# Performance work log

Measured on AMD Instinct MI355X. Metric: run time of the kernel, lower is better.

Reference implementation:

```python
"""Two-layer hybrid decoder trunk (YOCO-style dual path).

Layer 0 (mixer A): DSA-style sparse attention. A lightweight token indexer scores every
causal key, each query keeps the top k = min(256, SEQ/4) keys, and attention runs over
the gathered keys only.
After layer 0 a single shared K/V (keys, values, MoBA block means) is produced from the
residual stream.
Layer 1 (mixer B): MoBA-style block-sparse attention over that shared K/V. Each query
keeps the top-3 fully-past blocks of 256 plus its own block, causal inside its own block.
Both mixers use QK-RMSNorm and a SiLU gate path of branch width. They share one
T5-style relative-position bias table.

Inputs : x (BATCH, SEQ, D_MODEL) float32 plus the parameters built in setup_inputs().
Output : (BATCH, SEQ, D_MODEL)
"""
import math
import jax, jax.numpy as jnp
from jax import lax
import numpy as np

D_MODEL = 1024
BATCH = 16
SEQ = 2048
DEPTH = 2

N_HEADS = 16
HEAD_DIM = D_MODEL // N_HEADS
N_KV_HEADS = 4
GROUP = N_HEADS // N_KV_HEADS
ATTN_WIDTH = N_HEADS * HEAD_DIM
KV_WIDTH = N_KV_HEADS * HEAD_DIM
IDX_HEADS = 8
IDX_DIM = 64
DSA_TOPK_MAX = 256
MOBA_BLOCK = 256
MOBA_TOPK = 3
REL_BUCKETS = 32
REL_MAX_DIST = 128
EPS = 1e-6
N_A_LAYERS = max(1, DEPTH // 2)
N_B_LAYERS = DEPTH - N_A_LAYERS
QBLK_A = 64
QBLK_B = 16
A_PARTS = [ATTN_WIDTH, KV_WIDTH, KV_WIDTH, ATTN_WIDTH, IDX_HEADS * IDX_DIM, IDX_HEADS, IDX_DIM]
A_COLS = sum(A_PARTS)
A_SPLITS = list(np.cumsum(A_PARTS)[:-1])


def rmsnorm(x, g):
    xf = x.astype(jnp.float32)
    y = xf * lax.rsqrt(jnp.mean(xf * xf, axis=-1, keepdims=True) + EPS)
    return (y * g.astype(jnp.float32)).astype(x.dtype)


def rel_bucket(dist):
    """T5 unidirectional bucket of causal distance t - s (int32)."""
    n = jnp.maximum(dist, 0)
    max_exact = REL_BUCKETS // 2
    nf = jnp.maximum(n, 1).astype(jnp.float32)
    large = max_exact + (jnp.log(nf / max_exact) / math.log(REL_MAX_DIST / max_exact)
                         * (REL_BUCKETS - max_exact)).astype(jnp.int32)
    large = jnp.minimum(large, REL_BUCKETS - 1)
    return jnp.where(n < max_exact, n, large)


def dsa_layer(x, norm_g, w_in, qn_g, kn_g, w_out, rel_bias):
    B, T, _ = x.shape
    h = rmsnorm(x, norm_g)
    q, k, v, gate, iq, iw, ik = jnp.split(h @ w_in, A_SPLITS, axis=-1)
    q = rmsnorm(q.reshape(B, T, N_KV_HEADS, GROUP, HEAD_DIM), qn_g)
    k = rmsnorm(k.reshape(B, T, N_KV_HEADS, HEAD_DIM), kn_g)
    v = v.reshape(B, T, N_KV_HEADS, HEAD_DIM)
    iq = iq.reshape(B, T, IDX_HEADS, IDX_DIM)
    iw = iw * IDX_HEADS ** -0.5
    topk = min(DSA_TOPK_MAX, T // 4)
    nblk = T // QBLK_A
    spos = jnp.arange(T)
    bidx = jnp.arange(B)[:, None, None]

    def block(i):
        t0 = i * QBLK_A
        qb = lax.dynamic_slice_in_dim(q, t0, QBLK_A, axis=1)
        iqb = lax.dynamic_slice_in_dim(iq, t0, QBLK_A, axis=1)
        iwb = lax.dynamic_slice_in_dim(iw, t0, QBLK_A, axis=1)
        tpos = t0 + jnp.arange(QBLK_A)
        causal = spos[None, :] <= tpos[:, None]
        isc = jnp.einsum('bqhd,bsd->bqhs', iqb, ik) * IDX_DIM ** -0.5
        iscore = jnp.einsum('bqh,bqhs->bqs', iwb, jax.nn.relu(isc)).astype(jnp.float32)
        iscore = jnp.where(causal[None], iscore, -jnp.inf)
        _, sel = lax.top_k(iscore, topk)
        valid = sel <= tpos[None, :, None]
        ks = k[bidx, sel]
        vs = v[bidx, sel]
        logits = jnp.einsum('bqgjd,bqkgd->bqgjk', qb, ks).astype(jnp.float32) * HEAD_DIM ** -0.5
        bias = rel_bias[rel_bucket(tpos[None, :, None] - sel)]
        bias = bias.reshape(B, QBLK_A, topk, N_KV_HEADS, GROUP).transpose(0, 1, 3, 4, 2)
        logits = jnp.where(valid[:, :, None, None, :], logits + bias.astype(jnp.float32), -jnp.inf)
        p = jax.nn.softmax(logits, axis=-1).astype(vs.dtype)
        o = jnp.einsum('bqgjk,bqkgd->bqgjd', p, vs)
        return o.reshape(B, QBLK_A, ATTN_WIDTH)

    o = lax.map(block, jnp.arange(nblk))
    o = o.transpose(1, 0, 2, 3).reshape(B, T, ATTN_WIDTH)
    return x + (o * jax.nn.silu(gate)) @ w_out


def shared_kv(x, norm_g, w_kv, kn_g):
    """Shared K/V for all mixer-B layers, as block-major keys/values and block means."""
    B, T, _ = x.shape
    h = rmsnorm(x, norm_g)
    k, v = jnp.split(h @ w_kv, 2, axis=-1)
    k = rmsnorm(k.reshape(B, T, N_KV_HEADS, HEAD_DIM), kn_g)
    v = v.reshape(B, T, N_KV_HEADS, HEAD_DIM)
    nb = -(-T // MOBA_BLOCK)
    pad = nb * MOBA_BLOCK - T
    kp = jnp.pad(k, ((0, 0), (0, pad), (0, 0), (0, 0)))
    vp = jnp.pad(v, ((0, 0), (0, pad), (0, 0), (0, 0)))
    kb = kp.reshape(B, nb, MOBA_BLOCK, N_KV_HEADS, HEAD_DIM).transpose(0, 3, 1, 2, 4)
    vb = vp.reshape(B, nb, MOBA_BLOCK, N_KV_HEADS, HEAD_DIM).transpose(0, 3, 1, 2, 4)
    counts = jnp.minimum(T - jnp.arange(nb) * MOBA_BLOCK, MOBA_BLOCK).astype(kb.dtype)
    kmean = kb.sum(axis=3) / counts[None, None, :, None]
    return kb, vb, kmean


def moba_layer(x, norm_g, w_in, qn_g, w_out, rel_bias, kb, vb, kmean):
    B, T, _ = x.shape
    h = rmsnorm(x, norm_g)
    q, gate = jnp.split(h @ w_in, 2, axis=-1)
    q = rmsnorm(q.reshape(B, T, N_KV_HEADS, GROUP, HEAD_DIM), qn_g)
    nb = kb.shape[2]
    nsel = min(MOBA_TOPK, nb - 1)
    bias_g = rel_bias.reshape(REL_BUCKETS, N_KV_HEADS, GROUP).transpose(1, 0, 2)
    r = jnp.arange(MOBA_BLOCK)
    bidx = jnp.arange(B)[:, None, None, None]
    gidx = jnp.arange(N_KV_HEADS)[None, None, :, None]
    nblk = T // QBLK_B

    def block(i):
        t0 = i * QBLK_B
        own = t0 // MOBA_BLOCK
        qb = lax.dynamic_slice_in_dim(q, t0, QBLK_B, axis=1)
        tpos = t0 + jnp.arange(QBLK_B)
        own_blk = jnp.full((B, QBLK_B, N_KV_HEADS, 1), own, dtype=jnp.int32)
        own_ok = jnp.ones((B, QBLK_B, N_KV_HEADS, 1), dtype=bool)
        if nsel > 0:
            gs = jnp.einsum('bqgjd,bgnd->bqgn', qb, kmean).astype(jnp.float32)
            gs = jnp.where(jnp.arange(nb) < own, gs, -jnp.inf)
            gv, sel = lax.top_k(gs, nsel)
            blocks = jnp.concatenate([sel.astype(jnp.int32), own_blk], axis=-1)
            ok = jnp.concatenate([jnp.isfinite(gv), own_ok], axis=-1)
        else:
            blocks, ok = own_blk, own_ok
        S = blocks.shape[-1]
        ks = kb[bidx, gidx, blocks]
        vs = vb[bidx, gidx, blocks]
        kpos = blocks[..., None] * MOBA_BLOCK + r
        mask = ok[..., None] & (kpos <= tpos[None, :, None, None, None])
        logits = jnp.einsum('bqgjd,bqgsrd->bqgjsr', qb, ks).astype(jnp.float32) * HEAD_DIM ** -0.5
        bucket = rel_bucket(tpos[None, :, None, None, None] - kpos)
        bias = bias_g[gidx[..., None], bucket]
        bias = jnp.moveaxis(bias, -1, 3).astype(jnp.float32)
        logits = jnp.where(mask[:, :, :, None], logits + bias, -jnp.inf)
        logits = logits.reshape(B, QBLK_B, N_KV_HEADS, GROUP, S * MOBA_BLOCK)
        p = jax.nn.softmax(logits, axis=-1).astype(vs.dtype)
        p = p.reshape(B, QBLK_B, N_KV_HEADS, GROUP, S, MOBA_BLOCK)
        o = jnp.einsum('bqgjsr,bqgsrd->bqgjd', p, vs)
        return o.reshape(B, QBLK_B, ATTN_WIDTH)

    o = lax.map(block, jnp.arange(nblk))
    o = o.transpose(1, 0, 2, 3).reshape(B, T, ATTN_WIDTH)
    return x + (o * jax.nn.silu(gate)) @ w_out


def setup_inputs(seed: int = 0) -> dict:
    key = jax.random.key(seed)
    ks = jax.random.split(key, 16)
    f32 = jnp.float32

    def nrm(k, shape, scale):
        return jax.random.normal(k, shape, f32) * scale

    def gain(k, shape):
        return 1.0 + 0.02 * jax.random.normal(k, shape, f32)

    return {
        "x": jax.random.normal(ks[0], (BATCH, SEQ, D_MODEL), f32),
        "norm_a_g": gain(ks[1], (N_A_LAYERS, D_MODEL)),
        "w_in_a": nrm(ks[2], (N_A_LAYERS, D_MODEL, A_COLS), D_MODEL ** -0.5),
        "qn_a_g": gain(ks[3], (N_A_LAYERS, HEAD_DIM)),
        "kn_a_g": gain(ks[4], (N_A_LAYERS, HEAD_DIM)),
        "w_out_a": nrm(ks[5], (N_A_LAYERS, ATTN_WIDTH, D_MODEL), ATTN_WIDTH ** -0.5),
        "rel_bias": nrm(ks[6], (REL_BUCKETS, N_HEADS), 0.5),
        "norm_kv_g": gain(ks[7], (D_MODEL,)),
        "w_kv": nrm(ks[8], (D_MODEL, 2 * KV_WIDTH), D_MODEL ** -0.5),
        "kn_b_g": gain(ks[9], (HEAD_DIM,)),
        "norm_b_g": gain(ks[10], (N_B_LAYERS, D_MODEL)),
        "w_in_b": nrm(ks[11], (N_B_LAYERS, D_MODEL, 2 * ATTN_WIDTH), D_MODEL ** -0.5),
        "qn_b_g": gain(ks[12], (N_B_LAYERS, HEAD_DIM)),
        "w_out_b": nrm(ks[13], (N_B_LAYERS, ATTN_WIDTH, D_MODEL), ATTN_WIDTH ** -0.5),
    }


def reference(x, norm_a_g, w_in_a, qn_a_g, kn_a_g, w_out_a, rel_bias, norm_kv_g, w_kv,
              kn_b_g, norm_b_g, w_in_b, qn_b_g, w_out_b):
    h = x
    kb = vb = kmean = None
    for layer in range(DEPTH):
        if layer < N_A_LAYERS:
            h = dsa_layer(h, norm_a_g[layer], w_in_a[layer], qn_a_g[layer], kn_a_g[layer],
                          w_out_a[layer], rel_bias)
            if layer == N_A_LAYERS - 1:
                kb, vb, kmean = shared_kv(h, norm_kv_g, w_kv, kn_b_g)
        else:
            j = layer - N_A_LAYERS
            h = moba_layer(h, norm_b_g[j], w_in_b[j], qn_b_g[j], w_out_b[j], rel_bias,
                           kb, vb, kmean)
    return h
```

## Files before the change

### kernel.hip

```cpp
#include <hip/hip_runtime.h>
#include <hip/hip_cooperative_groups.h>
#include <cstdio>
#include <cstdint>
__device__ __forceinline__ int lane_id_hw() { unsigned z = 0u; asm volatile("" : "+v"(z)); return (int)__builtin_amdgcn_mbcnt_hi(~0u, __builtin_amdgcn_mbcnt_lo(~0u, z)); }
namespace pg8 {
#define PG8_LAS __attribute__((address_space(3)))
typedef unsigned short bf16_t;
typedef short bf16x8 __attribute__((ext_vector_type(8)));
typedef float f32x4 __attribute__((ext_vector_type(4)));
typedef unsigned u32x4 __attribute__((ext_vector_type(4)));
constexpr int BM = 256, BK = 64, HALF = 128, HTB = HALF * BK * 2  , STAGE_BYTES = 8 * HTB, NXCD = 8, WGM = 8;

__host__ __device__ __forceinline__ int lds_byte(int r, int c) { const int st = (r >> 4) * 2 + (c >> 5), rr = r & 15, cc = c & 31, ob = rr * 64 + cc * 2; return st * 1024 + (ob ^ (((ob >> 9) & 1) << 5)); }
__host__ __device__ __forceinline__ void stage_rc(int b, int& R, int& C) { const int st = b / 1024, sb = b % 1024, swz = sb ^ (((sb >> 9) & 1) << 5); R = (st >> 1) * 16 + swz / 64; C = (st & 1) * 32 + (swz % 64) / 2; }
__host__ __device__ __forceinline__ int perm32(int rho) { const int n = rho >> 4, i = rho & 15; return 8 * (i >> 2) + 4 * n + (i & 3); }

struct Unit { int pm, pn; };
struct Gemm { const bf16_t* A; const bf16_t* Bt; int M, N, K; };

struct StaticOrder {
    int nM, nN, nwg, G, c;
    __host__ __device__ void init(int M, int N, int G_, int c_) { nM = M / BM; nN = N / BM; nwg = nM * nN; G = G_; c = c_; }
    __host__ __device__ bool next(int i, Unit& u) const {
        const long L = (long)i * G + c; if (L >= nwg) return false;
// ... 194 lines not shown
#define XB_XGEN(j)  (2304 + 64 * (j))
#define XB_TOP      3328
#define XB_TOPGEN   3392
#define XCD_BAR_WORDS 3456
#define XB_SPIN_CAP (1u << 18)

__device__ __forceinline__ unsigned xb_ld(unsigned* p)              { return __hip_atomic_load(p, __ATOMIC_RELAXED, __HIP_MEMORY_SCOPE_AGENT); }
__device__ __forceinline__ unsigned xb_add(unsigned* p, unsigned v) { return __hip_atomic_fetch_add(p, v, __ATOMIC_RELAXED, __HIP_MEMORY_SCOPE_AGENT); }
__device__ __forceinline__ unsigned xb_xcc_id() { return (unsigned)__builtin_amdgcn_s_getreg((3 << 11) | 20) & 0xFu; }
#define XB_SPIN(cond, bar) do { unsigned _sp = 0; while (cond) { __builtin_amdgcn_s_sleep(1); \
    if ((++_sp & 255u) == 0u) { if (xb_ld(&(bar)[XB_TMO])) break; if (_sp > XB_SPIN_CAP) { atomicAdd(&(bar)[XB_TMO], 1u); break; } } } } while (0)

struct XcdBarrier {
    unsigned* bar; unsigned x; unsigned total;
    volatile LAS unsigned* st;
};

__device__ __forceinline__ XcdBarrier xcd_barrier_post(unsigned* bar, volatile LAS unsigned* st, bool lead_, unsigned total_) {
    XcdBarrier b; b.bar = bar; b.x = xb_xcc_id(); b.st = st; b.total = total_;
    if (lead_) (void)xb_add(&bar[XB_XCNT(b.x)], 1u);
    return b;
}
__device__ __forceinline__ void xcd_barrier_complete(unsigned* bar, unsigned x, unsigned& nloc, unsigned& nx, unsigned G) {
    unsigned sum, cnt, mine, sp = 0u;
    for (;;) {
        sum = 0u; cnt = 0u; mine = 0u;
#pragma unroll
        for (unsigned j = 0; j < 16; ++j) { const unsigned c = xb_ld(&bar[XB_XCNT(j)]); sum += c; cnt += (c > 0u) ? 1u : 0u; mine = (j == x) ? c : mine; }
        if (sum == G) break;
        __builtin_amdgcn_s_sleep(1);
        if ((++sp & 255u) == 0u) { if (xb_ld(&bar[XB_TMO])) break; if (sp > XB_SPIN_CAP) { atomicAdd(&bar[XB_TMO], 1u); break; } }
    }
    nloc = mine > 0u ? mine : 1u; nx = cnt > 0u ? cnt : 1u;
}

__device__ __forceinline__ void xcd_barrier(const XcdBarrier& b, bool lead_) {
    asm volatile("s_waitcnt vmcnt(0)" ::: "memory");
    __syncthreads();
    if (lead_) {
        unsigned* bar = b.bar;
        __builtin_amdgcn_s_waitcnt(0);
        unsigned nloc = b.st[0], nx = b.st[1];
        if (nloc == 0u) { xcd_barrier_complete(bar, b.x, nloc, nx, b.total); b.st[0] = nloc; b.st[1] = nx; }
        const unsigned old = xb_add(&bar[XB_XSUB(b.x)], 1u);
        const unsigned gen = old / nloc;
        if (old + 1u == (gen + 1u) * nloc) {
            __builtin_amdgcn_fence(__ATOMIC_RELEASE, "agent");
            asm volatile("s_waitcnt vmcnt(0)" ::: "memory");
            if (nx > 1u) {
            const unsigned og = xb_add(&bar[XB_TOP], 1u);
            const unsigned tg = og / nx;
            if (og + 1u == (tg + 1u) * nx) xb_add(&bar[XB_TOPGEN], 1u);
            else XB_SPIN(xb_ld(&bar[XB_TOPGEN]) == tg, bar);
            }
            if (nx == 1u) (void)__hip_atomic_fetch_add(&bar[XB_XGEN(b.x)], 1u, __ATOMIC_RELAXED, __HIP_MEMORY_SCOPE_AGENT);
            __builtin_amdgcn_fence(__ATOMIC_ACQUIRE, "agent");
            if (nx > 1u) xb_add(&bar[XB_XGEN(b.x)], 1u);
            asm volatile("s_waitcnt vmcnt(0)" ::: "memory");
        } else {
            XB_SPIN(xb_ld(&bar[XB_XGEN(b.x)]) == gen, bar);
            __builtin_amdgcn_fence(__ATOMIC_ACQUIRE, "agent");
            asm volatile("s_waitcnt vmcnt(0)" ::: "memory");
        }
    }
    __syncthreads();
}

DI int slot_of(int gc) { const int u = gc & 255; return (gc & ~255) + 128 * ((u >> 5) & 1) + 32 * (u >> 6) + 16 * ((u >> 2) & 1) + 4 * ((u >> 3) & 3) + (u & 3); }

typedef pg8::f32x4 accq;
DI int pi32(int r) { return (r & ~12) | ((r & 4) << 1) | ((r & 8) >> 1); }
DI size_t kv_tile_elem(int row) { return (size_t)(row >> 5) * 16384; }
DI bf16* k_piece(bf16* KV, int row, int g, int bj, int fq) {
  return KV + kv_tile_elem(row) + (size_t)(((g * 4 + 2 * bj + (fq >> 1)) * 64 + (fq & 1) * 32 + pi32(row & 31)) * 8);
}
struct OrderR : pg8::StaticOrder {
  const float* rv; unsigned ldsb; int wv; mutable int k;
  DI void a_ready(const pg8::Unit& u) const {
    if (wv == 0) { const float* src = rv + (size_t)u.pm * 256 + lane_id_hw() * 4; unsigned keep; const unsigned dst = (unsigned)__builtin_amdgcn_readfirstlane((int)(ldsb + (unsigned)(k & 1) * 1024u));
      asm volatile("s_mov_b32 %0, m0\n\ts_mov_b32 m0, %2\n\ts_nop 0\n\tglobal_load_lds_dwordx4 %1, off\n\ts_mov_b32 m0, %0\n\ts_nop 0" : "=&s"(keep) : "v"(src), "s"(dst) : "memory"); }
    ++k;
  }
};
DI void load_gain(float (&gv)[2][2][4], const float* g, int fq, float sc) {
#pragma unroll
  for (int bj = 0; bj < 2; ++bj)
#pragma unroll
    for (int n = 0; n < 2; ++n)
#pragma unroll
      for (int e = 0; e < 4; ++e) gv[bj][n][e] = g[32 * bj + 8 * fq + 4 * n + e] * sc;
}
template <int ACT  > DI void plain_store(const accq (&acc)[2][2][4][2], int ai, int m, float sc, bf16* dst) {
#pragma unroll
  for (int bj = 0; bj < 2; ++bj) {
    float v[8];
#pragma unroll
    for (int n = 0; n < 2; ++n)
#pragma unroll
      for (int e = 0; e < 4; ++e) { float t = acc[ai][bj][m][n][e] * sc; if (ACT == 1) t = silu_f(t); v[4 * n + e] = t; }
    u32x4 w; w.x = cvtpk(v[0], v[1]); w.y = cvtpk(v[2], v[3]); w.z = cvtpk(v[4], v[5]); w.w = cvtpk(v[6], v[7]);
    *(u32x4*)(dst + 32 * bj) = w;
  }
}
DI void v_store_scaled(const accq (&acc)[2][2][4][2], int ai, int m, bf16* KV, int row, int g, int fq, float sc) {
  const int i = row & 31;
  bf16* base = KV + kv_tile_elem(row) + (size_t)((16 + g * 4 + (i >> 4)) * 512 + ((i >> 3) & 1) * 256 + (i & 7));
#pragma unroll
  for (int bj = 0; bj < 2; ++bj)
#pragma unroll
    for (int n = 0; n < 2; ++n)
#pragma unroll
      for (int e = 0; e < 4; e += 2) {
        const unsigned pk = cvtpk(acc[ai][bj][m][n][e] * sc, acc[ai][bj][m][n][e + 1] * sc);
        const int r = 8 * fq + 4 * n + e;
        base[bj * 1024 + r * 8] = (bf16)(pk & 0xffffu); base[bj * 1024 + (r + 1) * 8] = (bf16)(pk >> 16);
      }
}

struct EpiA {
  static constexpr bool PERM = false, AFTER_DRAIN = false;
  bf16 *Q, *KV, *SG, *IQ, *IK; float* IW; const float *qn_g, *kn_g; const LAS float* rl; mutable int k;
  DI void operator()(const accq (&acc)[2][2][4][2], const pg8::Unit& u, int wr, int wc, int fr, int fq) const {
    const int pn = u.pn, row0 = u.pm * 256 + wr * 64 + fr; const LAS float* rinv = rl + (k & 1) * 256 - u.pm * 256; ++k;
    if (pn <= 4) {
      float gv[2][2][4]; load_gain(gv, pn < 4 ? qn_g : kn_g, fq, pn < 4 ? C2 : 1.0f);
#pragma unroll
      for (int ai = 0; ai < 2; ++ai)
#pragma unroll
        for (int m = 0; m < 4; ++m) { const int row = row0 + 128 * ai + 16 * m; const float ri = rinv[row];
          float v[2][2][4]; float ss = 0.f;
#pragma unroll
          for (int bj = 0; bj < 2; ++bj)
#pragma unroll
            for (int n = 0; n < 2; ++n)
#pragma unroll
              for (int e = 0; e < 4; ++e) { v[bj][n][e] = acc[ai][bj][m][n][e] * ri; ss += v[bj][n][e] * v[bj][n][e]; }
          ss += __shfl_xor(ss, 16); ss += __shfl_xor(ss, 32);
          const float rn = rsqrtf(ss * (1.0f / 64.0f) + EPS);
#pragma unroll
          for (int bj = 0; bj < 2; ++bj) {
            u32x4 w; w.x = cvtpk(v[bj][0][0] * rn * gv[bj][0][0], v[bj][0][1] * rn * gv[bj][0][1]); w.y = cvtpk(v[bj][0][2] * rn * gv[bj][0][2], v[bj][0][3] * rn * gv[bj][0][3]);
            w.z = cvtpk(v[bj][1][0] * rn * gv[bj][1][0], v[bj][1][1] * rn * gv[bj][1][1]); w.w = cvtpk(v[bj][1][2] * rn * gv[bj][1][2], v[bj][1][3] * rn * gv[bj][1][3]);
            bf16* dst = pn < 4 ? Q + (size_t)row * 1024 + (4 * pn + wc) * 64 + 8 * fq + 32 * bj : k_piece(KV, row, wc, bj, fq);
            *(u32x4*)dst = w; } }
    } else if (pn == 5) {
#pragma unroll
      for (int ai = 0; ai < 2; ++ai)
#pragma unroll
        for (int m = 0; m < 4; ++m) { const int row = row0 + 128 * ai + 16 * m; v_store_scaled(acc, ai, m, KV, row, wc, fq, rinv[row]); }
    } else if (pn <= 9) {
#pragma unroll
      for (int ai = 0; ai < 2; ++ai)
#pragma unroll
        for (int m = 0; m < 4; ++m) { const int row = row0 + 128 * ai + 16 * m; plain_store<1>(acc, ai, m, rinv[row], SG + (size_t)row * 1024 + 256 * (pn - 6) + 64 * wc + 8 * fq); }
    } else if (pn <= 11) {
#pragma unroll
      for (int ai = 0; ai < 2; ++ai)
#pragma unroll
        for (int m = 0; m < 4; ++m) { const int row = row0 + 128 * ai + 16 * m; plain_store<0>(acc, ai, m, 0.125f * rinv[row], IQ + (size_t)row * 512 + 256 * (pn - 10) + 64 * wc + 8 * fq); }
    } else {
      if (wc == 0) {
#pragma unroll
        for (int ai = 0; ai < 2; ++ai)
#pragma unroll
          for (int m = 0; m < 4; ++m) { const int row = row0 + 128 * ai + 16 * m; const float sc = rinv[row];
#pragma unroll
            for (int bj = 0; bj < 2; ++bj) { u32x4 w; w.x = cvtpk(acc[ai][bj][m][0][0] * sc, acc[ai][bj][m][0][1] * sc); w.y = cvtpk(acc[ai][bj][m][0][2] * sc, acc[ai][bj][m][0][3] * sc);
              w.z = cvtpk(acc[ai][bj][m][1][0] * sc, acc[ai][bj][m][1][1] * sc); w.w = cvtpk(acc[ai][bj][m][1][2] * sc, acc[ai][bj][m][1][3] * sc);
              *(u32x4*)(IK + (size_t)(row >> 5) * 2048 + (size_t)(((2 * bj + (fq >> 1)) * 64 + (fq & 1) * 32 + pi32(row & 31)) * 8)) = w; } }
      } else if (wc == 1 && fq == 0) {
#pragma unroll
        for (int ai = 0; ai < 2; ++ai)
#pragma unroll
          for (int m = 0; m < 4; ++m) { const int row = row0 + 128 * ai + 16 * m; float* d = IW + (size_t)row * 8; const float sc = 0.35355339059327373f * rinv[row];
            *(f32x4*)d = acc[ai][0][m][0] * sc; *(f32x4*)(d + 4) = acc[ai][0][m][1] * sc; }
      }
    }
  }
};
DI float row_rinv(const float* ssq, int row) {
  const f32x4* p = (const f32x4*)(ssq + (size_t)row * 16); const f32x4 a = p[0], b = p[1], c = p[2], d = p[3];
  const float t = (((a.x + a.y) + (a.z + a.w)) + ((b.x + b.y) + (b.z + b.w))) + (((c.x + c.y) + (c.z + c.w)) + ((d.x + d.y) + (d.z + d.w)));
  return rsqrtf(t * (1.0f / 1024.0f) + EPS);
}
struct EpiB {
  static constexpr bool PERM = false, AFTER_DRAIN = false;
  bf16 *Q, *KV, *SG; const float *qn_g, *kn_g; const LAS float* rl; float* KM; mutable int k;
  DI void operator()(const accq (&acc)[2][2][4][2], const pg8::Unit& u, int wr, int wc, int fr, int fq) const {
    const int pn = u.pn, row0 = u.pm * 256 + wr * 64 + fr; const LAS float* rinv2 = rl + (k & 1) * 256 - u.pm * 256; ++k;
    if (pn == 0 || (pn >= 2 && pn <= 5)) {
      float gv[2][2][4]; load_gain(gv, pn == 0 ? kn_g : qn_g, fq, pn == 0 ? 1.0f : C2);
      float cs[2][2][4];
#pragma unroll
      for (int bj = 0; bj < 2; ++bj)
#pragma unroll
        for (int n = 0; n < 2; ++n)
#pragma unroll
          for (int e = 0; e < 4; ++e) cs[bj][n][e] = 0.f;
#pragma unroll
      for (int ai = 0; ai < 2; ++ai)
#pragma unroll
        for (int m = 0; m < 4; ++m) { const int row = row0 + 128 * ai + 16 * m; const float ri = rinv2[row];
          float v[2][2][4]; float ss = 0.f;
#pragma unroll
          for (int bj = 0; bj < 2; ++bj)
#pragma unroll
            for (int n = 0; n < 2; ++n)
#pragma unroll
              for (int e = 0; e < 4; ++e) { v[bj][n][e] = acc[ai][bj][m][n][e] * ri; ss += v[bj][n][e] * v[bj][n][e]; }
          ss += __shfl_xor(ss, 16); ss += __shfl_xor(ss, 32);
          const float rn = rsqrtf(ss * (1.0f / 64.0f) + EPS);
#pragma unroll
          for (int bj = 0; bj < 2; ++bj) {
#pragma unroll
            for (int n = 0; n < 2; ++n)
#pragma unroll
              for (int e = 0; e < 4; ++e) { v[bj][n][e] = v[bj][n][e] * rn * gv[bj][n][e]; cs[bj][n][e] += v[bj][n][e]; }
            u32x4 w; w.x = cvtpk(v[bj][0][0], v[bj][0][1]); w.y = cvtpk(v[bj][0][2], v[bj][0][3]); w.z = cvtpk(v[bj][1][0], v[bj][1][1]); w.w = cvtpk(v[bj][1][2], v[bj][1][3]);
            bf16* dst = pn != 0 ? Q + (size_t)row * 1024 + (4 * (pn - 2) + wc) * 64 + 8 * fq + 32 * bj : k_piece(KV, row, wc, bj, fq);
            *(u32x4*)dst = w; } }
      if (pn == 0) {
        float* km = KM + ((size_t)((u.pm >> 3) * 4 + wc) * 8 + (u.pm & 7)) * 64 + 8 * fq;
#pragma unroll
        for (int bj = 0; bj < 2; ++bj)
#pragma unroll
          for (int n = 0; n < 2; ++n)
#pragma unroll
            for (int e = 0; e < 4; ++e) { float t = cs[bj][n][e]; t += __shfl_xor(t, 1); t += __shfl_xor(t, 2); t += __shfl_xor(t, 4); t += __shfl_xor(t, 8);
              if (fr == 0) atomicAdd(km + 32 * bj + 4 * n + e, t * (1.0f / 256.0f)); }
      }
    } else if (pn == 1) {
#pragma unroll
      for (int ai = 0; ai < 2; ++ai)
#pragma unroll
        for (int m = 0; m < 4; ++m) { const int row = row0 + 128 * ai + 16 * m; const float ri = rinv2[row];
          v_store_scaled(acc, ai, m, KV, row, wc, fq, ri); }
    } else {
#pragma unroll
      for (int ai = 0; ai < 2; ++ai)
#pragma unroll
        for (int m = 0; m < 4; ++m) { const int row = row0 + 128 * ai + 16 * m; plain_store<1>(acc, ai, m, rinv2[row], SG + (size_t)row * 1024 + 256 * (pn - 6) + 64 * wc + 8 * fq); }
    }
  }
};
DI void unpack8(const u32x4 w, float (&f)[8]) { f[0] = bflo(w.x); f[1] = bfhi(w.x); f[2] = bflo(w.y); f[3] = bfhi(w.y); f[4] = bflo(w.z); f[5] = bfhi(w.z); f[6] = bflo(w.w); f[7] = bfhi(w.w); }
struct EpiRes {
  static constexpr bool PERM = false, AFTER_DRAIN = false;
  const bf16* res; float* out; LAS unsigned char* stg0;
  DI void operator()(const accq (&acc)[2][2][4][2], const pg8::Unit& u, int wr, int wc, int fr, int fq) const {
    const int row0 = u.pm * 256 + wr * 64 + fr, col0 = u.pn * 256 + 64 * wc + 8 * fq; LAS unsigned char* stg = stg0 + (wr * 4 + wc) * 2304; const int lane = fq * 16 + fr, r8 = lane >> 3, p8 = lane & 7;
#pragma unroll
    for (int ai = 0; ai < 2; ++ai)
#pragma unroll
      for (int m = 0; m < 4; ++m) { const size_t off = (size_t)(row0 + 128 * ai + 16 * m) * 1024 + col0;
#pragma unroll
        for (int bj = 0; bj < 2; ++bj) { float f[8]; unpack8(*(const u32x4*)(res + off + 32 * bj), f);
          f32x4 o0 = acc[ai][bj][m][0], o1 = acc[ai][bj][m][1];
          o0.x += f[0]; o0.y += f[1]; o0.z += f[2]; o0.w += f[3]; o1.x += f[4]; o1.y += f[5]; o1.z += f[6]; o1.w += f[7];
          *(LAS f32x4*)(stg + fr * 144 + fq * 32) = o0; *(LAS f32x4*)(stg + fr * 144 + fq * 32 + 16) = o1;
          asm volatile("" ::: "memory");
          const f32x4 a = *(const LAS f32x4*)(stg + r8 * 144 + p8 * 16), b = *(const LAS f32x4*)(stg + (r8 + 8) * 144 + p8 * 16);
          float* ob = out + (size_t)(row0 - fr + 128 * ai + 16 * m) * 1024 + u.pn * 256 + 64 * wc + 32 * bj + 4 * p8;
          __builtin_nontemporal_store(a, (f32x4*)(ob + (size_t)r8 * 1024)); __builtin_nontemporal_store(b, (f32x4*)(ob + (size_t)(r8 + 8) * 1024));
          asm volatile("" ::: "memory"); } }
  }
};
struct EpiRes2 {
  static constexpr bool PERM = false, AFTER_DRAIN = false;
  bf16* xh; float* ssq;
  DI void operator()(const accq (&acc)[2][2][4][2], const pg8::Unit& u, int wr, int wc, int fr, int fq) const {
    const int row0 = u.pm * 256 + wr * 64 + fr, col0 = u.pn * 256 + 64 * wc + 8 * fq;
#pragma unroll
    for (int ai = 0; ai < 2; ++ai)
#pragma unroll
      for (int m = 0; m < 4; ++m) { const int row = row0 + 128 * ai + 16 * m; const size_t off = (size_t)row * 1024 + col0; float ss = 0.f;
#pragma unroll
        for (int bj = 0; bj < 2; ++bj) { float f[8]; unpack8(*(const u32x4*)(xh + off + 32 * bj), f);
#pragma unroll
          for (int n = 0; n < 2; ++n)
#pragma unroll
            for (int e = 0; e < 4; ++e) { f[4 * n + e] += acc[ai][bj][m][n][e]; ss += f[4 * n + e] * f[4 * n + e]; }
          u32x4 w; w.x = cvtpk(f[0], f[1]); w.y = cvtpk(f[2], f[3]); w.z = cvtpk(f[4], f[5]); w.w = cvtpk(f[6], f[7]);
          *(u32x4*)(xh + off + 32 * bj) = w; }
        ss += __shfl_xor(ss, 16); ss += __shfl_xor(ss, 32);
        if (fq == 0) ssq[(size_t)row * 16 + u.pn * 4 + wc] = ss; }
  }
};
DI int srccol_A(int gc) { if (gc < 3072) return gc; if (gc < 3136) return 3080 + (gc - 3072); if (gc < 3144) return 3072 + (gc - 3136); return -1; }
DI void trans_item(const float* W, int Ns, const float* gk, bf16* Wt, int item, int nblk, int kindA, LAS float* scr, int lane) {
  const int kb = item / nblk, nb = item % nblk, k0 = 64 * kb, gc0 = 32 * nb;
  const int n = lane & 31, gc = gc0 + n; const int sc = kindA ? srccol_A(gc) : gc;
  const int c = lane & 7;
  float v[32];
  const float* wp = W + (size_t)(k0 + (lane >> 5)) * Ns + (sc >= 0 ? sc : 0);
#pragma unroll
  for (int i = 0; i < 32; ++i) v[i] = __builtin_nontemporal_load(wp + (size_t)(2 * i) * Ns);
  f32x4 g0 = {1.f, 1.f, 1.f, 1.f}, g1 = {1.f, 1.f, 1.f, 1.f};
  if (gk) { g0 = *(const f32x4*)(gk + k0 + 8 * c); g1 = *(const f32x4*)(gk + k0 + 8 * c + 4); }
#pragma unroll
  for (int i = 0; i < 32; ++i) scr[(2 * i + (lane >> 5)) * 33 + n] = sc >= 0 ? v[i] : 0.f;
  asm volatile("s_waitcnt lgkmcnt(0)" ::: "memory");
#pragma unroll
  for (int j = 0; j < 4; ++j) { const int nn = (lane >> 3) + 8 * j; const LAS float* s = scr + (8 * c) * 33 + nn;
    u32x4 o; o.x = cvtpk(s[0 * 33] * g0.x, s[1 * 33] * g0.y); o.y = cvtpk(s[2 * 33] * g0.z, s[3 * 33] * g0.w); o.z = cvtpk(s[4 * 33] * g1.x, s[5 * 33] * g1.y); o.w = cvtpk(s[6 * 33] * g1.z, s[7 * 33] * g1.w);
    *(u32x4*)(Wt + (size_t)slot_of(gc0 + nn) * 1024 + k0 + 8 * c) = o; }
  asm volatile("s_waitcnt lgkmcnt(0)" ::: "memory");
}

DI int kidx(int r, int hi) { return 16 * (r >> 3) + 8 * hi + (r & 7); }
DI void k_dma(const char* ksrc  , unsigned voff  , unsigned lds_slot  ) {
  unsigned keep;
  asm volatile("s_waitcnt lgkmcnt(0)\n\ts_mov_b32 %0, m0\n\ts_mov_b32 m0, %3\n\ts_nop 0\n\t"
               "global_load_lds_dwordx4 %1, %2\n\tglobal_load_lds_dwordx4 %1, %2 offset:1024\n\tglobal_load_lds_dwordx4 %1, %2 offset:2048\n\tglobal_load_lds_dwordx4 %1, %2 offset:3072\n\t"
               "s_mov_b32 m0, %0" : "=&s"(keep) : "v"(voff), "s"(ksrc), "s"(lds_slot) : "memory");
}
DI void v_load(bf16x8 (&vf)[4], const char* vsrc  , unsigned voff) {
  asm volatile("global_load_dwordx4 %0, %4, %5\n\tglobal_load_dwordx4 %1, %4, %5 offset:1024\n\tglobal_load_dwordx4 %2, %4, %5 offset:2048\n\tglobal_load_dwordx4 %3, %4, %5 offset:3072"
               : "=&v"(vf[0]), "=&v"(vf[1]), "=&v"(vf[2]), "=&v"(vf[3]) : "v"(voff), "s"(vsrc) : "memory");
}
DI void kv_wait(bf16x8 (&vf)[4]) { asm volatile("s_waitcnt vmcnt(0)" : "+v"(vf[0]), "+v"(vf[1]), "+v"(vf[2]), "+v"(vf[3]) :: "memory"); }
DI void qk_tile(f32x16 (&c)[2], const LAS unsigned char* kslot  , const bf16x8 (&qf)[2][4]) {
  bf16x8 kf[4];
#pragma unroll
  for (int s = 0; s < 4; ++s) kf[s] = *(const LAS bf16x8*)(kslot + s * 1024);
#pragma unroll
  for (int j = 0; j < 2; ++j) {
    f32x16 z;
#pragma unroll
    for (int r = 0; r < 16; ++r) z[r] = 0.f;
    c[j] = MFMA32(kf[0], qf[j][0], z);
#pragma unroll
    for (int s = 1; s < 4; ++s) c[j] = MFMA32(kf[s], qf[j][s], c[j]);
  }
}
DI void add_bias(f32x16 (&c)[2], const LAS float* bt0, int dist0) {
#pragma unroll
  for (int j = 0; j < 2; ++j) { const LAS float* tp = bt0 + j * 192 + (dist0 + 8);
#pragma unroll
    for (int r = 0; r < 16; ++r) c[j][r] += tp[23 - (16 * (r >> 3) + (r & 7))]; }
}
template <int MODE> DI void sm_pv(f32x16 (&O)[2][2], float (&l)[2], const f32x16 (&c)[2], const bf16x8 (&vf4)[4], unsigned m) {
#pragma unroll
  for (int j = 0; j < 2; ++j) {
    float p[16]; float ls = 0.f;
#pragma unroll
    for (int r = 0; r < 16; ++r) {
      const float e = __builtin_amdgcn_exp2f(c[j][r]);
      if (MODE == 0) { const unsigned ext = (unsigned)__builtin_amdgcn_sbfe((int)m, r, 1); p[r] = __uint_as_float(__float_as_uint(e) & ext); }
      else p[r] = e;
      ls += p[r];
    }
    if (MODE == 1) ls = __uint_as_float(__float_as_uint(ls) & m);
    l[j] += ls;
    bf16x8 pk[2];
#pragma unroll
    for (int s = 0; s < 2; ++s) { u32x4 w; w.x = cvtpk(p[8 * s], p[8 * s + 1]); w.y = cvtpk(p[8 * s + 2], p[8 * s + 3]); w.z = cvtpk(p[8 * s + 4], p[8 * s + 5]); w.w = cvtpk(p[8 * s + 6], p[8 * s + 7]);
      if (MODE == 1) { w.x &= m; w.y &= m; w.z &= m; w.w &= m; }
      pk[s] = __builtin_bit_cast(bf16x8, w); }
#pragma unroll
    for (int dt = 0; dt < 2; ++dt)
#pragma unroll
      for (int s = 0; s < 2; ++s) O[j][dt] = MFMA32(vf4[dt * 2 + s], pk[s], O[j][dt]);
  }
}
DI void attn_store(const f32x16 (&O)[2][2], const float (&l)[2], const bf16* SG, bf16* OG, size_t row0, int head0, LAS unsigned char* stg, int lane) {
  const int q = lane & 31, hi = lane >> 5, rr = lane >> 3, pc = lane & 7;
  const size_t goff = (row0 + rr) * 1024 + (size_t)head0 * 64 + 8 * pc;
  u32x4 sg[2][4];
// ... 344 lines not shown
  const int lo = args.ph_lo, hi = args.ph_hi;
#ifndef PH_MASK
#define PH_MASK 0x1ff
#endif
#ifndef REP_MASK
#define REP_MASK 0
#endif
#define IN(k) (((PH_MASK >> (k)) & 1) && lo <= (k) && (k) < hi)
#define NREP(k) ((((REP_MASK) >> (k)) & 1) ? 2 : 1)
#if MK_N_LAUNCHES == 1
  const bool grouped = (G == 256);
  XcdBarrier xbar = xcd_barrier_post((unsigned*)TABPTR(15), (volatile LAS unsigned*)(lds + L_MISC), wave == 0 && lane_id_hw() == 0, (unsigned)G);
  XcdBarrier xbarL = xcd_barrier_post((unsigned*)(TABPTR(15) + 16384 * (1 + (bx & 7))), (volatile LAS unsigned*)(lds + L_MISC) + 2, wave == 0 && lane_id_hw() == 0, (unsigned)(G / 8));
#define SEAM(k) do { if (IN(k) && (hi > (k) + 1)) { if ((k) == 0 || !grouped) xcd_barrier(xbar, wave == 0 && lane_id_hw() == 0); else xcd_barrier(xbarL, wave == 0 && lane_id_hw() == 0); } } while (0)
#else
#define SEAM(k) do { } while (0)
#endif
  const int gw = vcu * 8 + wave, NGW = G * 8;

  if (IN(0)) {
    LOAD_PTRS();
    FRESH_TID(tid); const int lane = tid & 63;
    LAS float* scr = (LAS float*)(lds + wave * 8448);
    constexpr int I_A = 16 * (NCOL_A / 32), I_O = 16 * 32, I_KV = 16 * 16, I_B = 16 * 64;
    constexpr int NITEMS = I_A + I_O + I_KV + I_B + I_O;
#define P0_ITEM(it_) do { int r = (it_); \
      if (r < I_A) { trans_item(P.w_in_a, 3144, P.norm_a_g, P.WtA, r, NCOL_A / 32, 1, scr, lane); break; } r -= I_A; \
      if (r < I_O) { trans_item(P.w_out_a, 1024, nullptr, P.WtOA, r, 32, 0, scr, lane); break; } r -= I_O; \
      if (r < I_KV) { trans_item(P.w_kv, 512, P.norm_kv_g, P.WtB, r, 16, 0, scr, lane); break; } r -= I_KV; \
      if (r < I_B) { trans_item(P.w_in_b, 2048, P.norm_b_g, P.WtB + (size_t)512 * 1024, r, 64, 0, scr, lane); break; } r -= I_B; \
      trans_item(P.w_out_b, 1024, nullptr, P.WtOB, r, 32, 0, scr, lane); } while (0)
    int itw = gw;
    for (int m = gw; m < MTOK; m += 4 * NGW) {
      f32x4 v[4][4]; float ss[4];
#pragma unroll
      for (int u = 0; u < 4; ++u) { const int mm = m + u * NGW; const f32x4* xr = (const f32x4*)(P.x + (size_t)(mm < MTOK ? mm : m) * 1024) + lane;
#pragma unroll
        for (int j = 0; j < 4; ++j) v[u][j] = __builtin_nontemporal_load(xr + 64 * j); }
      if (itw < NITEMS) { P0_ITEM(itw); itw += NGW; }
#pragma unroll
      for (int u = 0; u < 4; ++u) { float a = 0.f;
#pragma unroll
        for (int j = 0; j < 4; ++j) a += (v[u][j].x * v[u][j].x + v[u][j].y * v[u][j].y) + (v[u][j].z * v[u][j].z + v[u][j].w * v[u][j].w);
        ss[u] = a; }
#pragma unroll
      for (int o = 1; o < 64; o <<= 1) {
#pragma unroll
        for (int u = 0; u < 4; ++u) ss[u] += __shfl_xor(ss[u], o); }
#pragma unroll
      for (int u = 0; u < 4; ++u) { const int mm = m + u * NGW; if (mm < MTOK) {
          u32x2* o8 = (u32x2*)(P.XN + (size_t)mm * 1024) + lane;
#pragma unroll
          for (int j = 0; j < 4; ++j) { u32x2 w; w.x = cvtpk(v[u][j].x, v[u][j].y); w.y = cvtpk(v[u][j].z, v[u][j].w); o8[64 * j] = w; }
          if (lane == 0) P.RINV[mm] = rsqrtf(ss[u] * (1.0f / 1024.0f) + EPS); } }
    }
    for (; itw < NITEMS; itw += NGW) P0_ITEM(itw);
#undef P0_ITEM
    for (int i = gw * 64 + lane; i < NBATCH * 4 * 8 * 64; i += NGW * 64) P.KM[i] = 0.f;
    __syncthreads();
  }
  SEAM(0);
  if (IN(1)) for (int rep_ = 0; rep_ < NREP(1); ++rep_) {
    LOAD_PTRS();
    pg8::Gemm g{P.XN, P.WtA, MTOK, NCOL_A, 1024}; OrderR S; S.init(MTOK, NCOL_A, G, bx); S.rv = P.RINV; S.ldsb = (unsigned)(uintptr_t)(lds + L_EPI); S.wv = wave; S.k = 0;
    EpiA E{P.Q, P.KV, P.SG, P.IQ, P.IK, P.IW, P.qn_a_g, P.kn_a_g, (const LAS float*)(lds + L_EPI), 0};
    pg8::gemm_phase<EpiA, OrderR, true, true>(lds, g, S, E, wave);
    __syncthreads();
  }
  SEAM(1);
  if (IN(2)) for (int rep_ = 0; rep_ < NREP(2); ++rep_) {
    LOAD_PTRS();
    { FRESH_TID(tidb); build_btab(lds, P.rel_bias, tidb); }
#pragma unroll 1
    for (int i = 0; ; ++i) { int b, qt;
      if (G == 256) { if (i >= 4) break; const int c = vcu & 31; b = 2 * (vcu >> 5) + (i >> 1); qt = (i & 1) ? c : 63 - c; }
      else { const int u = vcu + i * G; if (u >= 1024) break; b = u >> 6; qt = 63 - (u & 63); }
      dsa_unit(lds, P, b, qt, wave); }
    __syncthreads();
  }
  SEAM(2);
  if (IN(3)) for (int rep_ = 0; rep_ < NREP(3); ++rep_) {
    LOAD_PTRS();
    pg8::Gemm g{P.OG, P.WtOA, MTOK, 1024, 1024}; pg8::StaticOrder S; S.init(MTOK, 1024, G, bx);
    EpiRes2 E{P.XN, P.SSQ};
    pg8::gemm_phase<EpiRes2, pg8::StaticOrder, true, true>(lds, g, S, E, wave);
    __syncthreads();
  }
  SEAM(3);
  if (IN(4)) { LOAD_PTRS(); FRESH_TID(tidr);
    if (G == 256) { if (tidr < 128) { const int r = 4096 * (bx & 7) + 128 * (bx >> 3) + tidr; P.RINV[r] = row_rinv(P.SSQ, r); } }
    else for (int r = bx * 512 + tidr; r < MTOK; r += G * 512) P.RINV[r] = row_rinv(P.SSQ, r); }
  SEAM(4);
  if (IN(5)) for (int rep_ = 0; rep_ < NREP(5); ++rep_) {
    LOAD_PTRS();
    pg8::Gemm g{P.XN, P.WtB, MTOK, NCOL_B, 1024}; OrderR S; S.init(MTOK, NCOL_B, G, bx); S.rv = P.RINV; S.ldsb = (unsigned)(uintptr_t)(lds + L_EPI); S.wv = wave; S.k = 0;
    EpiB E{P.Q, P.KV, P.SG, P.qn_b_g, P.kn_b_g, (const LAS float*)(lds + L_EPI), P.KM, 0};
    pg8::gemm_phase<EpiB, OrderR, true, true>(lds, g, S, E, wave);
    __syncthreads();
  }
  SEAM(5);
  if (IN(7)) for (int rep_ = 0; rep_ < NREP(7); ++rep_) {
    LOAD_PTRS();
    { FRESH_TID(tidb); build_btab(lds, P.rel_bias, tidb); }
#pragma unroll 1
    for (int i = 0; ; ++i) { int b, qt;
      if (G == 256) { if (i >= 4) break; const int c = vcu & 31; b = 2 * (vcu >> 5) + (i >> 1); qt = (i & 1) ? c : 63 - c; }
      else { const int u = vcu + i * G; if (u >= 1024) break; b = u >> 6; qt = 63 - (u & 63); }
      moba_unit(lds, P, b, qt, wave); }
    __syncthreads();
  }
  SEAM(7);
  if (IN(8)) for (int rep_ = 0; rep_ < NREP(8); ++rep_) {
    LOAD_PTRS();
    pg8::Gemm g{P.OG, P.WtOB, MTOK, 1024, 1024}; pg8::StaticOrder S; S.init(MTOK, 1024, G, bx);
    EpiRes E{P.XN, P.out, lds + L_EPI};
    pg8::gemm_phase<EpiRes, pg8::StaticOrder, true, true>(lds, g, S, E, wave);
  }
#undef IN
#undef SEAM
}

extern "C" void kernel_launch(void* const* d_in, const int* in_sizes, int n_in, void* d_out, int out_size, void* d_ws, size_t ws_size, hipStream_t stream) {
  static int grid = 0;
  if (grid == 0) {
    if (n_in != 14 || out_size != MTOK * DM || ws_size < WS_END) { fprintf(stderr, "kernel_launch: unexpected problem (n_in %d, out %d, ws %zu)\n", n_in, out_size, ws_size); grid = -1; return; }
    int dev = 0, cus = 0, per_cu = 0;
    if (hipGetDevice(&dev) != hipSuccess || hipDeviceGetAttribute(&cus, hipDeviceAttributeMultiprocessorCount, dev) != hipSuccess) { grid = -1; return; }
    if (hipFuncSetAttribute((const void*)fwd, hipFuncAttributeMaxDynamicSharedMemorySize, LDS_BYTES) != hipSuccess) { fprintf(stderr, "kernel_launch: hipFuncSetAttribute failed\n"); grid = -1; return; }
    if (hipOccupancyMaxActiveBlocksPerMultiprocessor(&per_cu, (const void*)fwd, 512, LDS_BYTES) != hipSuccess || per_cu < 1) { fprintf(stderr, "kernel_launch: occupancy query says %d\n", per_cu); per_cu = 1; }
    (void)hipGetLastError();
    grid = cus;
  }
  if (grid < 0) return;
  Args a{};
  for (int i = 0; i < 14; ++i) a.in[i] = (const float*)d_in[i];
  a.out = (float*)d_out; a.ws = (unsigned char*)d_ws;
#if MK_N_LAUNCHES == 1
  if (hipMemsetAsync(d_ws, 0, 16384 * 9, stream) != hipSuccess) { fprintf(stderr, "kernel_launch: memset of the barrier words failed\n"); return; }
  a.ph_lo = 0; a.ph_hi = NPHASE;
  void* kargs[] = {&a};
  hipError_t e = hipLaunchCooperativeKernel((const void*)fwd, dim3(grid), dim3(512), kargs, LDS_BYTES, stream);
  if (e != hipSuccess) fprintf(stderr, "kernel_launch: cooperative launch failed: %s\n", hipGetErrorString(e));
#else
#ifndef HOST_REP_MASK
#define HOST_REP_MASK 0
#endif
  for (int p = 0; p < NPHASE; ++p) { a.ph_lo = p; a.ph_hi = p + 1; for (int r = 0; r < (((HOST_REP_MASK >> p) & 1) ? 2 : 1); ++r) hipLaunchKernelGGL(fwd, dim3(grid), dim3(512), LDS_BYTES, stream, a); }
#endif
}
```

Baseline: 961.6 us.

## Drop the row-rinv phase by folding sum-of-squares reduction into neighbouring GEMM epilogues

The residual GEMM epilogue now reduces its per-wave partial sums of squares in LDS across the four column waves, so it writes 4 partials per row instead of 16. The standalone phase that turned those partials into RINV, together with its grid-wide seam, is removed. The next GEMM prefetches the 4-float partials per row into LDS through the A-ready hook and computes rsqrt inline in its epilogue. This removes one grid synchronisation and one pass over global memory, in exchange for an extra workgroup barrier in the residual epilogue and a larger LDS prefetch with repeated rsqrt work.

```diff
diff --git a/kernel.hip b/kernel.hip
--- a/kernel.hip
+++ b/kernel.hip
@@ -300,6 +300,16 @@
     ++k;
   }
 };
+struct OrderS : pg8::StaticOrder {
+  const float* sv; unsigned ldsb; int wv; mutable int k;
+  DI void a_ready(const pg8::Unit& u) const {
+    if (wv == 0) { const char* src = (const char*)(sv + (size_t)u.pm * 1024) + lane_id_hw() * 16; const unsigned dst0 = ldsb + (unsigned)(k & 1) * 4096u;
+#pragma unroll
+      for (int i = 0; i < 4; ++i) { unsigned keep; const unsigned d_ = (unsigned)__builtin_amdgcn_readfirstlane((int)(dst0 + (unsigned)i * 1024u)); const char* p_ = src + i * 1024;
+        asm volatile("s_mov_b32 %0, m0\n\ts_mov_b32 m0, %2\n\ts_nop 0\n\tglobal_load_lds_dwordx4 %1, off\n\ts_mov_b32 m0, %0\n\ts_nop 0" : "=&s"(keep) : "v"(p_), "s"(d_) : "memory"); } }
+    ++k;
+  }
+};
 DI void load_gain(float (&gv)[2][2][4], const float* g, int fq, float sc) {
 #pragma unroll
   for (int bj = 0; bj < 2; ++bj)
@@ -396,16 +406,12 @@
     }
   }
 };
-DI float row_rinv(const float* ssq, int row) {
-  const f32x4* p = (const f32x4*)(ssq + (size_t)row * 16); const f32x4 a = p[0], b = p[1], c = p[2], d = p[3];
-  const float t = (((a.x + a.y) + (a.z + a.w)) + ((b.x + b.y) + (b.z + b.w))) + (((c.x + c.y) + (c.z + c.w)) + ((d.x + d.y) + (d.z + d.w)));
-  return rsqrtf(t * (1.0f / 1024.0f) + EPS);
-}
 struct EpiB {
   static constexpr bool PERM = false, AFTER_DRAIN = false;
-  bf16 *Q, *KV, *SG; const float *qn_g, *kn_g; const LAS float* rl; float* KM; mutable int k;
+  bf16 *Q, *KV, *SG; const float *qn_g, *kn_g; const LAS f32x4* rl; float* KM; mutable int k;
   DI void operator()(const accq (&acc)[2][2][4][2], const pg8::Unit& u, int wr, int wc, int fr, int fq) const {
-    const int pn = u.pn, row0 = u.pm * 256 + wr * 64 + fr; const LAS float* rinv2 = rl + (k & 1) * 256 - u.pm * 256; ++k;
+    const int pn = u.pn, row0 = u.pm * 256 + wr * 64 + fr; const LAS f32x4* s4 = rl + (k & 1) * 256 - u.pm * 256; ++k;
+#define RINV2(row_) ({ const f32x4 p_ = s4[(row_)]; rsqrtf(((p_.x + p_.y) + (p_.z + p_.w)) * (1.0f / 1024.0f) + EPS); })
     if (pn == 0 || (pn >= 2 && pn <= 5)) {
       float gv[2][2][4]; load_gain(gv, pn == 0 ? kn_g : qn_g, fq, pn == 0 ? 1.0f : C2);
       float cs[2][2][4];
@@ -418,7 +424,7 @@
 #pragma unroll
       for (int ai = 0; ai < 2; ++ai)
 #pragma unroll
-        for (int m = 0; m < 4; ++m) { const int row = row0 + 128 * ai + 16 * m; const float ri = rinv2[row];
+        for (int m = 0; m < 4; ++m) { const int row = row0 + 128 * ai + 16 * m; const float ri = RINV2(row);
           float v[2][2][4]; float ss = 0.f;
 #pragma unroll
           for (int bj = 0; bj < 2; ++bj)
@@ -451,13 +457,13 @@
 #pragma unroll
       for (int ai = 0; ai < 2; ++ai)
 #pragma unroll
-        for (int m = 0; m < 4; ++m) { const int row = row0 + 128 * ai + 16 * m; const float ri = rinv2[row];
+        for (int m = 0; m < 4; ++m) { const int row = row0 + 128 * ai + 16 * m; const float ri = RINV2(row);
           v_store_scaled(acc, ai, m, KV, row, wc, fq, ri); }
     } else {
 #pragma unroll
       for (int ai = 0; ai < 2; ++ai)
 #pragma unroll
-        for (int m = 0; m < 4; ++m) { const int row = row0 + 128 * ai + 16 * m; plain_store<1>(acc, ai, m, rinv2[row], SG + (size_t)row * 1024 + 256 * (pn - 6) + 64 * wc + 8 * fq); }
+        for (int m = 0; m < 4; ++m) { const int row = row0 + 128 * ai + 16 * m; plain_store<1>(acc, ai, m, RINV2(row), SG + (size_t)row * 1024 + 256 * (pn - 6) + 64 * wc + 8 * fq); }
     }
   }
 };
@@ -485,7 +491,7 @@
 };
 struct EpiRes2 {
   static constexpr bool PERM = false, AFTER_DRAIN = false;
-  bf16* xh; float* ssq;
+  bf16* xh; float* ssq4; LAS float* part;
   DI void operator()(const accq (&acc)[2][2][4][2], const pg8::Unit& u, int wr, int wc, int fr, int fq) const {
     const int row0 = u.pm * 256 + wr * 64 + fr, col0 = u.pn * 256 + 64 * wc + 8 * fq;
 #pragma unroll
@@ -501,7 +507,10 @@
           u32x4 w; w.x = cvtpk(f[0], f[1]); w.y = cvtpk(f[2], f[3]); w.z = cvtpk(f[4], f[5]); w.w = cvtpk(f[6], f[7]);
           *(u32x4*)(xh + off + 32 * bj) = w; }
         ss += __shfl_xor(ss, 16); ss += __shfl_xor(ss, 32);
-        if (fq == 0) ssq[(size_t)row * 16 + u.pn * 4 + wc] = ss; }
+        if (fq == 0) part[wc * 256 + (row - u.pm * 256)] = ss; }
+    asm volatile("s_waitcnt lgkmcnt(0)" ::: "memory"); __builtin_amdgcn_s_barrier();
+    const int t = (wr * 4 + wc) * 64 + fq * 16 + fr;
+    if (t < 256) ssq4[(size_t)(u.pm * 256 + t) * 4 + u.pn] = (part[t] + part[256 + t]) + (part[512 + t] + part[768 + t]);
   }
 };
 DI int srccol_A(int gc) { if (gc < 3072) return gc; if (gc < 3136) return 3080 + (gc - 3072); if (gc < 3144) return 3072 + (gc - 3136); return -1; }
@@ -1012,20 +1021,16 @@
   if (IN(3)) for (int rep_ = 0; rep_ < NREP(3); ++rep_) {
     LOAD_PTRS();
     pg8::Gemm g{P.OG, P.WtOA, MTOK, 1024, 1024}; pg8::StaticOrder S; S.init(MTOK, 1024, G, bx);
-    EpiRes2 E{P.XN, P.SSQ};
+    EpiRes2 E{P.XN, P.SSQ, (LAS float*)(lds + L_EPI)};
     pg8::gemm_phase<EpiRes2, pg8::StaticOrder, true, true>(lds, g, S, E, wave);
     __syncthreads();
   }
   SEAM(3);
-  if (IN(4)) { LOAD_PTRS(); FRESH_TID(tidr);
-    if (G == 256) { if (tidr < 128) { const int r = 4096 * (bx & 7) + 128 * (bx >> 3) + tidr; P.RINV[r] = row_rinv(P.SSQ, r); } }
-    else for (int r = bx * 512 + tidr; r < MTOK; r += G * 512) P.RINV[r] = row_rinv(P.SSQ, r); }
-  SEAM(4);
   if (IN(5)) for (int rep_ = 0; rep_ < NREP(5); ++rep_) {
     LOAD_PTRS();
-    pg8::Gemm g{P.XN, P.WtB, MTOK, NCOL_B, 1024}; OrderR S; S.init(MTOK, NCOL_B, G, bx); S.rv = P.RINV; S.ldsb = (unsigned)(uintptr_t)(lds + L_EPI); S.wv = wave; S.k = 0;
-    EpiB E{P.Q, P.KV, P.SG, P.qn_b_g, P.kn_b_g, (const LAS float*)(lds + L_EPI), P.KM, 0};
-    pg8::gemm_phase<EpiB, OrderR, true, true>(lds, g, S, E, wave);
+    pg8::Gemm g{P.XN, P.WtB, MTOK, NCOL_B, 1024}; OrderS S; S.init(MTOK, NCOL_B, G, bx); S.sv = P.SSQ; S.ldsb = (unsigned)(uintptr_t)(lds + L_EPI); S.wv = wave; S.k = 0;
+    EpiB E{P.Q, P.KV, P.SG, P.qn_b_g, P.kn_b_g, (const LAS f32x4*)(lds + L_EPI), P.KM, 0};
+    pg8::gemm_phase<EpiB, OrderS, true, true>(lds, g, S, E, wave);
     __syncthreads();
   }
   SEAM(5);
```

Measured after the change: 954.3 us. No clear change (-0.8%).
